# Kernel tuning notes

Measured on AMD Instinct MI355X. Metric: run time of the kernel, lower is better.

The kernel has to match this reference:

```python
import jax, jax.numpy as jnp
from jax import lax
import numpy as np

D_MODEL = 1024
BATCH = 8
SEQ = 4096
DEPTH = 2

D_MIX = D_MODEL
N_MIXERS = 4
G_WIDTH = D_MIX // N_MIXERS
HEAD_DIM = 64
N_GROUP_HEADS = G_WIDTH // HEAD_DIM
D_FF = 2816
RMS_EPS = 1e-6
POOL_WINDOWS = (2, 4, 8, 16)
POOL_CH = G_WIDTH // len(POOL_WINDOWS)
RWKV_HEADS = N_GROUP_HEADS
RWKV_N = HEAD_DIM
RWKV_W_RANK = 64
RWKV_A_RANK = 32
RWKV_G_RANK = 64
RWKV_SIZES = (G_WIDTH, G_WIDTH, G_WIDTH, RWKV_W_RANK, RWKV_A_RANK, RWKV_G_RANK)
RWKV_COLS = sum(RWKV_SIZES)
RWKV_LN_EPS = 64e-5
NSA_HEADS = N_GROUP_HEADS
NSA_CMP_LEN = 32
NSA_CMP_STRIDE = 16
NSA_CMP_HIDDEN = 128
NSA_SEL_BLOCK = 64
NSA_TOP_N = 16
NSA_WINDOW = 512
NSA_QBLK = 64
NSA_FORCE_BONUS = 1e4
NSA_NEG = -1e9
NSA_SIZES = (G_WIDTH,) + (HEAD_DIM,) * 6 + (3 * NSA_HEADS,)
NSA_COLS = sum(NSA_SIZES)
CONV_WIDTH = 3
CONV_COLS = 3 * G_WIDTH
P_SIZES = (G_WIDTH, RWKV_COLS, NSA_COLS, CONV_COLS)
P_TOTAL = sum(P_SIZES)


def _splits(sizes):
    return [int(s) for s in np.cumsum(sizes)[:-1]]


def rms_norm(x, g, eps=RMS_EPS):
    xf = x.astype(jnp.float32)
    y = xf * lax.rsqrt(jnp.mean(xf * xf, axis=-1, keepdims=True) + eps)
    return (y * g.astype(jnp.float32)).astype(x.dtype)


def swiglu_ffn(x, g, w_gate, w_up, w_down):
    h = rms_norm(x, g)
    return (jax.nn.silu(h @ w_gate) * (h @ w_up)) @ w_down


def token_shift(u):
    return jnp.pad(u, ((0, 0), (1, 0), (0, 0)))[:, :-1]


def alibi_slopes(h):
    return 2.0 ** (-8.0 * jnp.arange(1, h + 1, dtype=jnp.float32) / h)


def pool_mixer(u, pool_w, pool_scale):
    B, S, _ = u.shape
    c = jnp.pad(jnp.cumsum(u.astype(jnp.float32), axis=1), ((0, 0), (1, 0), (0, 0)))
    t = jnp.arange(S)
    outs = []
    for gi, w in enumerate(POOL_WINDOWS):
        sl = slice(gi * POOL_CH, (gi + 1) * POOL_CH)
        lo = jnp.maximum(t + 1 - w, 0)
        total = c[:, 1:, sl] - c[:, lo, sl]
        cnt = (t + 1 - lo).astype(jnp.float32)[None, :, None]
        outs.append(total / cnt)
    pooled = jnp.stack(outs, axis=2).astype(u.dtype)
    ug = u.reshape(B, S, len(POOL_WINDOWS), POOL_CH)
    y = jnp.einsum('bsgc,gcd->bsgd', pooled - ug, pool_w).reshape(B, S, G_WIDTH)
    return y * pool_scale


def _rwkv_step(state, inp):
    r_t, k_t, v_t, w_t, kk_t, akk_t = inp
    sa = jnp.einsum('bhvk,bhk->bhv', state, kk_t)
    state = (state * w_t[:, :, None, :]
             - sa[..., None] * akk_t[:, :, None, :]
             + v_t[..., None] * k_t[:, :, None, :])
    y = jnp.einsum('bhvk,bhk->bhv', state, r_t)
    return state, y


def rwkv7_mixer(p, mu, w0, w_up, a0, a_up, g_up, k_k, k_a, r_k, ln_w, ln_b):
    B, S, _ = p.shape
    H, N = RWKV_HEADS, RWKV_N
    p = p + mu * (token_shift(p) - p)
    r, k, v, wd, ad, gd = jnp.split(p, _splits(RWKV_SIZES), axis=-1)
    w = (w0 + jnp.tanh(wd) @ w_up).astype(jnp.float32)
    decay = jnp.exp(-jnp.exp(-jax.nn.softplus(-w) - 0.5))
    a = jax.nn.sigmoid(a0 + ad @ a_up)
    g = jax.nn.sigmoid(gd) @ g_up
    kk = (k * k_k).reshape(B, S, H, N).astype(jnp.float32)
    kk = kk * lax.rsqrt(jnp.maximum(jnp.sum(kk * kk, axis=-1, keepdims=True), 1e-24))
    k = k * (1 + (a - 1) * k_a)

    def heads(z):
        return z.reshape(B, S, H, N).astype(jnp.float32)

    r_h, k_h, v_h, a_h = heads(r), heads(k), heads(v), heads(a)
    xs = tuple(jnp.swapaxes(z, 0, 1) for z in (r_h, k_h, v_h, heads(decay), kk, kk * a_h))
    state0 = jnp.zeros((B, H, N, N), jnp.float32)
    _, ys = lax.scan(_rwkv_step, state0, xs)
    y = jnp.swapaxes(ys, 0, 1)
    mean = jnp.mean(y, axis=-1, keepdims=True)
    var = jnp.mean(jnp.square(y - mean), axis=-1, keepdims=True)
    y = ((y - mean) * lax.rsqrt(var + RWKV_LN_EPS)).reshape(B, S, G_WIDTH) * ln_w + ln_b
    bonus = jnp.sum(r_h * k_h * r_k, axis=-1, keepdims=True) * v_h
    out = (y + bonus.reshape(B, S, G_WIDTH)) * g
    return out.astype(p.dtype)


def nsa_mixer(p, q_norm_w, k_norm_w, cmp_pos, cmp_k_w1, cmp_k_w2, cmp_v_w1, cmp_v_w2):
    B, S, _ = p.shape
    H, Dh = NSA_HEADS, HEAD_DIM
    q, kc, vc, ksl, vsl, kwn, vwn, gates = jnp.split(p, _splits(NSA_SIZES), axis=-1)
    q = rms_norm(q.reshape(B, S, H, Dh), q_norm_w)
    scale = Dh ** -0.5
    slopes = alibi_slopes(H)
    t = jnp.arange(S)

    n_cmp = (S - NSA_CMP_LEN) // NSA_CMP_STRIDE + 1
    cmp_start = jnp.arange(n_cmp) * NSA_CMP_STRIDE
    idx = cmp_start[:, None] + jnp.arange(NSA_CMP_LEN)[None]

    def compress(u, w1, w2):
        blocks = u[:, idx] + cmp_pos
        return jax.nn.gelu(blocks.reshape(B, n_cmp, NSA_CMP_LEN * Dh) @ w1) @ w2

    k_cmp = rms_norm(compress(kc, cmp_k_w1, cmp_k_w2), k_norm_w[0])
    v_cmp = compress(vc, cmp_v_w1, cmp_v_w2)
    blk_end = cmp_start + NSA_CMP_LEN - 1
    dist = (t[:, None] - blk_end[None]).astype(jnp.float32)
    valid = dist >= 0
    s = jnp.einsum('bshd,bnd->bhsn', q, k_cmp).astype(jnp.float32) * scale - slopes[:, None, None] * dist
    s = jnp.where(valid, s, NSA_NEG)
    p_cmp = jax.nn.softmax(s, axis=-1) * valid
    o_cmp = jnp.einsum('bhsn,bnd->bshd', p_cmp.astype(v_cmp.dtype), v_cmp)

    n_sel = S // NSA_SEL_BLOCK
    n_top = min(NSA_TOP_N, n_sel)
    sel_start = jnp.arange(n_sel) * NSA_SEL_BLOCK
    overlap = ((cmp_start[:, None] <= sel_start[None] + NSA_SEL_BLOCK - 1)
               & (blk_end[:, None] >= sel_start[None])).astype(jnp.float32)
    imp = jnp.einsum('bhsn,nj->bsj', p_cmp, overlap)
    cur = t // NSA_SEL_BLOCK
    j = jnp.arange(n_sel)
    sel_ok = j[None] <= cur[:, None]
    forced = (j[None] == 0) | (j[None] == cur[:, None]) | (j[None] == cur[:, None] - 1)
    imp = jnp.where(sel_ok, imp + jnp.where(forced, NSA_FORCE_BONUS, 0.0), -1.0)
    _, sel_idx = lax.top_k(imp, n_top)

    k_sel_blocks = rms_norm(ksl, k_norm_w[1]).reshape(B, n_sel, NSA_SEL_BLOCK, Dh)
    v_sel_blocks = vsl.reshape(B, n_sel, NSA_SEL_BLOCK, Dh)
    pad = ((0, 0), (NSA_WINDOW, 0), (0, 0))
    k_win_p = jnp.pad(rms_norm(kwn, k_norm_w[2]), pad)
    v_win_p = jnp.pad(vwn, pad)

    n_qb = S // NSA_QBLK
    q_b = q.reshape(B, n_qb, NSA_QBLK, H, Dh).transpose(1, 0, 2, 3, 4)
    idx_b = sel_idx.reshape(B, n_qb, NSA_QBLK, n_top).transpose(1, 0, 2, 3)
    win_len = NSA_WINDOW + NSA_QBLK

    def block_fn(args):
        i, q_i, idx_i = args
        t_i = i * NSA_QBLK + jnp.arange(NSA_QBLK)
        k_g = jax.vmap(lambda kb, ib: kb[ib])(k_sel_blocks, idx_i)
        v_g = jax.vmap(lambda vb, ib: vb[ib])(v_sel_blocks, idx_i)
        pos = idx_i[..., None] * NSA_SEL_BLOCK + jnp.arange(NSA_SEL_BLOCK)
        d = (t_i[None, :, None, None] - pos).astype(jnp.float32)
        ss = (jnp.einsum('bqhd,bqnkd->bhqnk', q_i, k_g).astype(jnp.float32) * scale
              - slopes[None, :, None, None, None] * d[:, None])
        ss = jnp.where((d >= 0)[:, None], ss, NSA_NEG).reshape(B, H, NSA_QBLK, n_top * NSA_SEL_BLOCK)
        ps = jax.nn.softmax(ss, axis=-1).reshape(B, H, NSA_QBLK, n_top, NSA_SEL_BLOCK)
        o_sel = jnp.einsum('bhqnk,bqnkd->bqhd', ps.astype(v_g.dtype), v_g)
        kw_i = lax.dynamic_slice_in_dim(k_win_p, i * NSA_QBLK, win_len, axis=1)
        vw_i = lax.dynamic_slice_in_dim(v_win_p, i * NSA_QBLK, win_len, axis=1)
        s_pos = i * NSA_QBLK - NSA_WINDOW + jnp.arange(win_len)
        dw = (t_i[:, None] - s_pos[None]).astype(jnp.float32)
        okw = (dw >= 0) & (dw < NSA_WINDOW) & (s_pos[None] >= 0)
        sw = (jnp.einsum('bqhd,bkd->bhqk', q_i, kw_i).astype(jnp.float32) * scale
              - slopes[None, :, None, None] * dw[None, None])
        sw = jnp.where(okw, sw, NSA_NEG)
        pw = jax.nn.softmax(sw, axis=-1)
        o_win = jnp.einsum('bhqk,bkd->bqhd', pw.astype(vw_i.dtype), vw_i)
        return o_sel, o_win

    o_sel, o_win = lax.map(block_fn, (jnp.arange(n_qb), q_b, idx_b))
    o_sel = o_sel.transpose(1, 0, 2, 3, 4).reshape(B, S, H, Dh)
    o_win = o_win.transpose(1, 0, 2, 3, 4).reshape(B, S, H, Dh)
    gt = jax.nn.sigmoid(gates).reshape(B, S, H, 3)
    out = gt[..., 0:1] * o_cmp + gt[..., 1:2] * o_sel + gt[..., 2:3] * o_win
    return out.reshape(B, S, G_WIDTH)


def short_conv_mixer(p, conv_w):
    u, b, c = jnp.split(p, 3, axis=-1)
    z = c * u
    S = z.shape[1]
    zp = jnp.pad(z, ((0, 0), (CONV_WIDTH - 1, 0), (0, 0)))
    y = conv_w[0] * zp[:, 0:S]
    for jw in range(1, CONV_WIDTH):
        y = y + conv_w[jw] * zp[:, jw:jw + S]
    return b * y


def setup_inputs(seed: int = 0) -> dict:
    key = jax.random.key(seed)
    keys = iter(jax.random.split(key, 48))
    f32 = jnp.float32

    def nrm(shape, scale):
        return scale * jax.random.normal(next(keys), shape, f32)

    def gain(shape):
        return 1.0 + nrm(shape, 0.02)

    def unif(shape, lo, hi):
        return jax.random.uniform(next(keys), shape, f32, lo, hi)

    L, D, F, G, Dh = DEPTH, D_MODEL, D_FF, G_WIDTH, HEAD_DIM
    cmp_in = NSA_CMP_LEN * Dh
    return {
        "x": nrm((BATCH, SEQ, D), 1.0),
        "ffn1_norm": gain((L, D)),
        "ffn1_w_gate": nrm((L, D, F), D ** -0.5),
        "ffn1_w_up": nrm((L, D, F), D ** -0.5),
        "ffn1_w_down": nrm((L, F, D), F ** -0.5),
        "mix_norm": gain((L, D)),
        "w_in": nrm((L, D, P_TOTAL), D ** -0.5),
        "pool_w": nrm((L, len(POOL_WINDOWS), POOL_CH, POOL_CH), POOL_CH ** -0.5),
        "pool_scale": 1.0 + nrm((L, G), 0.1),
        "rwkv_mu": unif((L, RWKV_COLS), 0.0, 1.0),
        "rwkv_w0": unif((L, G), -6.0, -1.0),
        "rwkv_w_up": nrm((L, RWKV_W_RANK, G), 0.1 * RWKV_W_RANK ** -0.5),
        "rwkv_a0": nrm((L, G), 0.3),
        "rwkv_a_up": nrm((L, RWKV_A_RANK, G), 0.1 * RWKV_A_RANK ** -0.5),
# ... rest of the reference not shown
```

## Files before the change

kernel.hip:

```cpp
#include <hip/hip_runtime.h>
#include <hip/hip_cooperative_groups.h>
#include <cstdio>
#include <cstdint>
namespace cg = cooperative_groups;
#ifndef MK_COOP
#define MK_COOP 1
#endif
namespace pg8 {
#define PG8_LAS __attribute__((address_space(3)))
typedef unsigned short bf16_t;
typedef short bf16x8 __attribute__((ext_vector_type(8)));
typedef float f32x4 __attribute__((ext_vector_type(4)));
typedef unsigned u32x4 __attribute__((ext_vector_type(4)));
constexpr int BM = 256, BK = 64, HALF = 128, HTB = HALF * BK * 2  , STAGE_BYTES = 8 * HTB, NXCD = 8, WGM = 8;

__host__ __device__ __forceinline__ int lds_byte(int r, int c) { const int st = (r >> 4) * 2 + (c >> 5), rr = r & 15, cc = c & 31, ob = rr * 64 + cc * 2; return st * 1024 + (ob ^ (((ob >> 9) & 1) << 5)); }
__host__ __device__ __forceinline__ void stage_rc(int b, int& R, int& C) { const int st = b / 1024, sb = b % 1024, swz = sb ^ (((sb >> 9) & 1) << 5); R = (st >> 1) * 16 + swz / 64; C = (st & 1) * 32 + (swz % 64) / 2; }
__host__ __device__ __forceinline__ int perm32(int rho) { const int n = rho >> 4, i = rho & 15; return 8 * (i >> 2) + 4 * n + (i & 3); }

struct Unit { int pm, pn; };
struct Gemm { const bf16_t* A; const bf16_t* Bt; int M, N, K; };

struct StaticOrder {
    int nM, nN, nwg, G, c;
// ... 361 lines not shown
    else if ((r -= I_GU) < I_GU) { W = a.in[31] + (size_t)l * D * FF; K = D; N = FF; WT = (bf16_t*)(wb + WO_F2); kind = 1; gain = a.in[29] + l * D; }
    else if ((r -= I_GU) < I_DN) { W = a.in[32] + (size_t)l * D * FF; K = FF; N = D; WT = (bf16_t*)(wb + WO_D2); kind = 2; }
    else if ((r -= I_DN) < I_IN) { W = a.in[6] + (size_t)l * D * PT; K = D; N = PT; WT = (bf16_t*)(wb + WO_IN); kind = 3; gain = a.in[5] + l * D; }
    else if ((r -= I_IN) < I_OUT) { W = a.in[28] + (size_t)l * D * D; K = D; N = D; WT = (bf16_t*)(wb + WO_OUT); kind = 2; }
    else if ((r -= I_OUT) < I_C) { W = a.in[23] + (size_t)l * 2048 * 128; K = 2048; N = 128; WT = (bf16_t*)(wb + WO_CK); kind = 2; }
    else { r -= I_C; W = a.in[25] + (size_t)l * 2048 * 128; K = 2048; N = 128; WT = (bf16_t*)(wb + WO_CV); kind = 2; }
    const int nblk = (N + 31) >> 5, kb = r / nblk, nb = r - kb * nblk;
    d.W = W; d.gain = gain; d.WT = WT; d.K = K; d.N = N; d.kind = kind; d.k0 = 64 * kb; d.n0 = 32 * nb;
}
__device__ __forceinline__ void tr_load(const TrDesc& d, int lane, f32x4 (&v)[8]) {
    const int q4 = lane & 7, kr = lane >> 3, nn = d.n0 + 4 * q4, nc = nn < d.N ? nn : d.N - 4;
#pragma unroll
    for (int i = 0; i < 8; ++i) { const int kk = d.k0 + 8 * i + kr; f32x4 x = __builtin_nontemporal_load((const f32x4*)(d.W + (size_t)kk * d.N + nc));
        if (d.gain) x = x * d.gain[kk];
        if (nn >= d.N) x = (f32x4){0.f, 0.f, 0.f, 0.f};
        v[i] = x; }
}
__device__ __forceinline__ void tr_store(const TrDesc& d, int lane, const f32x4 (&v)[8], LAS float* scr) {
    { const int q4 = lane & 7, kr = lane >> 3;
#pragma unroll
      for (int i = 0; i < 8; ++i) { LAS float* p = scr + (8 * i + kr) * 33 + 4 * q4; p[0] = v[i][0]; p[1] = v[i][1]; p[2] = v[i][2]; p[3] = v[i][3]; } }
    LDS_WAIT();
    const int c = lane & 7;
#pragma unroll
    for (int j = 0; j < 4; ++j) { const int nl = (lane >> 3) + 8 * j, n = d.n0 + nl; const LAS float* s = scr + (8 * c) * 33 + nl;
        u32x4 o; o.x = pk2(s[0 * 33], s[1 * 33]); o.y = pk2(s[2 * 33], s[3 * 33]); o.z = pk2(s[4 * 33], s[5 * 33]); o.w = pk2(s[6 * 33], s[7 * 33]);
        if (n < d.N) *(u32x4*)(d.WT + (size_t)rowmap(d.kind, n) * d.K + d.k0 + 8 * c) = o; }
    LDS_WAIT();
}
__device__ __forceinline__ void prologue(const Args& a, LAS unsigned char* lds, int tid, int lane, int wave, int G, int bid, int rep) {
    LAS float* scr = (LAS float*)(lds + wave * 16384);
    const int gw = bid * 8 + wave, NGW = G * 8;
    if (bid == 0 && rep == 0 && tid < 64) ((unsigned*)(a.ws + WS_CTL))[tid * 64] = 0u;
    if (bid == 0 && tid < 33) ((const float**)(a.ws + WS_TAB))[tid] = a.in[tid];
    {
        constexpr int I_TOTAL = 2 * (4 * 16 * 88 + 2 * 44 * 32 + 16 * 82 + 16 * 32 + 2 * 32 * 4);
        TrDesc dc{}, dn{}; f32x4 vc[8] = {}, vn[8] = {};
        int it = gw;
        if (it < I_TOTAL) { tr_desc(a, it, dc); tr_load(dc, lane, vc); }
        while (it < I_TOTAL) {
            const int itn = it + NGW;
            if (itn < I_TOTAL) { tr_desc(a, itn, dn); tr_load(dn, lane, vn); }
            tr_store(dc, lane, vc, scr);
            dc = dn;
#pragma unroll
            for (int i = 0; i < 8; ++i) vc[i] = vn[i];
            it = itn;
        }
    }
    {
        const float* x = a.in[0]; bf16_t* XB = (bf16_t*)(a.ws + WS_XB); float* ssq = (float*)(a.ws + WS_SSQ);
#pragma unroll 4
        for (int m = gw; m < T; m += NGW) {
            const f32x4* xr = (const f32x4*)(x + (size_t)m * D) + 2 * lane; u32x4* brow = (u32x4*)(XB + (size_t)m * D) + lane;
#pragma unroll
            for (int j = 0; j < 2; ++j) { const f32x4 v0 = __builtin_nontemporal_load(xr + 128 * j), v1 = __builtin_nontemporal_load(xr + 128 * j + 1);
                u32x4 w; w.x = pk2(v0[0], v0[1]); w.y = pk2(v0[2], v0[3]); w.z = pk2(v1[0], v1[1]); w.w = pk2(v1[2], v1[3]); brow[64 * j] = w;
                float ss = ((v0[0] * v0[0] + v0[1] * v0[1]) + (v0[2] * v0[2] + v0[3] * v0[3])) + ((v1[0] * v1[0] + v1[1] * v1[1]) + (v1[2] * v1[2] + v1[3] * v1[3])); ss = red8(ss);
                if ((lane & 7) == 0) ssq[(size_t)m * 16 + 8 * j + (lane >> 3)] = ss; }
        }
    }
    for (int e = bid * 512 + tid; e < 2 * 73728; e += G * 512) {
        const int l = e / 73728; int r = e - l * 73728; bf16_t* img = (bf16_t*)(a.ws + WS_IMG + (size_t)l * IMG_LSTRIDE);
        if (r < 16384) { const int k = r >> 8, n = r & 255, np = ((n & ~63) + 16 * (2 * ((n & 63) >> 5) + ((n >> 2) & 1)) + 4 * ((n >> 3) & 3) + (n & 3)); img[IMG_RW / 2 + np * 72 + k] = (bf16_t)f2bf(a.in[11][l * 16384 + r]); continue; } r -= 16384;
        if (r < 8192) { const int k = r >> 8, n = r & 255, np = ((n & ~63) + 16 * (2 * ((n & 63) >> 5) + ((n >> 2) & 1)) + 4 * ((n >> 3) & 3) + (n & 3)); img[IMG_RW / 2 + 18432 + np * 40 + k] = (bf16_t)f2bf(a.in[13][l * 8192 + r]); continue; } r -= 8192;
        if (r < 16384) { const int k = r >> 8, n = r & 255, np = ((n & ~63) + 16 * (2 * ((n & 63) >> 5) + ((n >> 2) & 1)) + 4 * ((n >> 3) & 3) + (n & 3)); img[IMG_RW / 2 + 28672 + np * 72 + k] = (bf16_t)f2bf(a.in[14][l * 16384 + r]); continue; } r -= 16384;
        if (r < 16384) { const int g = r >> 12, c = (r >> 6) & 63, d = r & 63, dp = (d & 32) + 16 * ((d >> 2) & 1) + 4 * ((d >> 3) & 3) + (d & 3); img[IMG_POOL / 2 + (g * 64 + dp) * 72 + c] = (bf16_t)f2bf(a.in[7][l * 16384 + r]); continue; } r -= 16384;
        { const int kv = r >> 13, j = (r >> 6) & 127, d = r & 63; img[IMG_W2 / 2 + (kv * 64 + d) * 136 + j] = (bf16_t)f2bf((kv ? a.in[26] : a.in[24])[l * 8192 + (r & 8191)]); }
    }
    __syncthreads();
    for (int task = bid; task < 256; task += G) {
        const int l = task >> 7, kv = (task >> 6) & 1, part = task & 63;
        const float* pos = a.in[22] + l * 2048; const float* w1 = (kv ? a.in[25] : a.in[23]) + (size_t)l * 2048 * 128;
        const int j = tid & 127, sub = tid >> 7; float s = 0.f;
#pragma unroll
        for (int i = 0; i < 8; ++i) { const int ii = part * 32 + sub * 8 + i; s += pos[ii] * w1[(size_t)ii * 128 + j]; }
        LAS float* red = (LAS float*)lds;
        __syncthreads(); red[tid] = s; __syncthreads();
        if (tid < 128) ((float*)(a.ws + WS_CBP))[((l * 2 + kv) * 64 + part) * 128 + tid] = (red[tid] + red[tid + 128]) + (red[tid + 256] + red[tid + 384]);
    }
    __syncthreads();
}
__device__ __forceinline__ void pool_phase(const Args& a, int l, LAS unsigned char* lds, int tid, int lane, int wave, int G, int bid) {
    const bf16_t* P = (const bf16_t*)(a.ws + WS_P); bf16_t* Y = (bf16_t*)(a.ws + WS_Y);
    LAS bf16_t* U = (LAS bf16_t*)lds;
    LAS bf16_t* Dm = (LAS bf16_t*)(lds + 40960);
    LAS bf16_t* Wt = (LAS bf16_t*)(lds + 40960 + 33792);
    const float* pw = INTAB(a)[7] + l * 16384; const float* psc = INTAB(a)[8] + l * 256;
    { const u32x4* img = (const u32x4*)(a.ws + WS_IMG + (size_t)l * IMG_LSTRIDE + IMG_POOL); u32x4 r[5];
#pragma unroll
      for (int i = 0; i < 5; ++i) { const int q = tid + 512 * i; r[i] = img[q < 2304 ? q : 2303]; }
#pragma unroll
      for (int i = 0; i < 5; ++i) { const int q = tid + 512 * i; if (q < 2304) *(LAS u32x4*)((LAS unsigned char*)Wt + q * 16) = r[i]; } }
    for (int tile = bid; tile < T / 64; tile += G) {
        const int t0 = tile * 64, s0 = t0 & (SEQ - 1);
        __syncthreads();
        { u32x4 rr[5];
#pragma unroll
          for (int i = 0; i < 5; ++i) { const int pc = tid + 512 * i, r = pc >> 5, c8 = pc & 31, s = s0 - 16 + r; const int rowc = s >= 0 ? t0 - 16 + r : t0;
              rr[i] = *(const u32x4*)(P + (size_t)rowc * PLD + PC_A + c8 * 8); if (s < 0) rr[i] = (u32x4){0u, 0u, 0u, 0u}; }
#pragma unroll
          for (int i = 0; i < 5; ++i) { const int pc = tid + 512 * i, r = pc >> 5, c8 = pc & 31; *(LAS u32x4*)(U + r * 256 + c8 * 8) = rr[i]; } }
        __syncthreads();
        { const int c = tid & 255, half = tid >> 8, wlen = 2 << (c >> 6), tk0 = half * 32;
          float sum = 0.f;
          for (int jj = 1; jj < wlen; ++jj) sum += bf2f(U[(tk0 + 16 - jj) * 256 + c]);
#pragma unroll 8
          for (int tk = tk0; tk < tk0 + 32; ++tk) { const int r = tk + 16, s = s0 + tk, cnt = (s + 1 < wlen) ? s + 1 : wlen;
              const float cur = bf2f(U[r * 256 + c]), old = bf2f(U[(r - wlen + 1) * 256 + c]); sum += cur;
              Dm[tk * 264 + c] = (bf16_t)f2bf(sum * __builtin_amdgcn_rcpf((float)cnt) - cur); sum -= old; } }
        __syncthreads();
        { const int g = wave >> 1, n0 = (wave & 1) * 32;
            for (int mt = 0; mt < 4; ++mt) {
                const f32x4 z = (f32x4){0.f, 0.f, 0.f, 0.f};
                const f32x4 a0 = mma16(Dm + 16 * mt * 264 + g * 64, 264, Wt + (g * 64 + n0) * 72, 72, 64, lane, z), a1 = mma16(Dm + 16 * mt * 264 + g * 64, 264, Wt + (g * 64 + n0 + 16) * 72, 72, 64, lane, z);
                const int tok = 16 * mt + (lane & 15), col = g * 64 + n0 + 8 * (lane >> 4); const f32x4 s0v = *(const f32x4*)(psc + col), s1v = *(const f32x4*)(psc + col + 4);
                u32x4 w; w.x = pk2(a0[0] * s0v[0], a0[1] * s0v[1]); w.y = pk2(a0[2] * s0v[2], a0[3] * s0v[3]); w.z = pk2(a1[0] * s1v[0], a1[1] * s1v[1]); w.w = pk2(a1[2] * s1v[2], a1[3] * s1v[3]);
                *(u32x4*)(Y + (size_t)(t0 + tok) * D + col) = w; } }
    }
    __syncthreads();
}
__device__ __forceinline__ void unpack8(const u32x4 v, float (&f)[8]) {
    f[0] = bf_lo(v.x); f[1] = bf_hi(v.x); f[2] = bf_lo(v.y); f[3] = bf_hi(v.y); f[4] = bf_lo(v.z); f[5] = bf_hi(v.z); f[6] = bf_lo(v.w); f[7] = bf_hi(v.w);
}
__device__ __forceinline__ void conv_phase(const Args& a, int l, int tid, int G, int bid) {
    const bf16_t* __restrict__ P = (const bf16_t*)(a.ws + WS_P); bf16_t* __restrict__ Y = (bf16_t*)(a.ws + WS_Y);
    const float* __restrict__ cw = INTAB(a)[27] + l * 768;
    const int ch = (tid & 31) * 8;
    float w0[8], w1[8], w2[8];
#pragma unroll
    for (int e = 0; e < 8; ++e) { w0[e] = cw[ch + e]; w1[e] = cw[256 + ch + e]; w2[e] = cw[512 + ch + e]; }
#pragma unroll 4
    for (int t = bid * 16 + (tid >> 5); t < T; t += G * 16) {
        const int s = t & (SEQ - 1);
        const bf16_t* pr = P + (size_t)t * PLD;
        const u32x4 z4 = (u32x4){0u, 0u, 0u, 0u};
        const u32x4 u0 = *(const u32x4*)(pr + PC_U + ch), c0 = *(const u32x4*)(pr + PC_CC + ch), b0 = *(const u32x4*)(pr + PC_BB + ch);
        const bf16_t* pr1 = s >= 1 ? pr - PLD : pr; const bf16_t* pr2 = s >= 2 ? pr - 2 * PLD : pr;
        u32x4 u1 = *(const u32x4*)(pr1 + PC_U + ch), c1 = *(const u32x4*)(pr1 + PC_CC + ch), u2 = *(const u32x4*)(pr2 + PC_U + ch), c2 = *(const u32x4*)(pr2 + PC_CC + ch);
        if (s < 1) { u1 = z4; c1 = z4; } if (s < 2) { u2 = z4; c2 = z4; }
        float fu0[8], fc0[8], fb0[8], fu1[8], fc1[8], fu2[8], fc2[8], o[8];
        unpack8(u0, fu0); unpack8(c0, fc0); unpack8(b0, fb0); unpack8(u1, fu1); unpack8(c1, fc1); unpack8(u2, fu2); unpack8(c2, fc2);
#pragma unroll
        for (int e = 0; e < 8; ++e) o[e] = fb0[e] * (w0[e] * (fc2[e] * fu2[e]) + w1[e] * (fc1[e] * fu1[e]) + w2[e] * (fc0[e] * fu0[e]));
        u32x4 w; w.x = pk2(o[0], o[1]); w.y = pk2(o[2], o[3]); w.z = pk2(o[4], o[5]); w.w = pk2(o[6], o[7]);
        *(u32x4*)(Y + (size_t)t * D + 768 + ch) = w;
    }
}
__device__ __forceinline__ void rwkv_prep_phase(const Args& a, int l, LAS unsigned char* lds, int tid, int lane, int wave, int G, int bid) {
    const bf16_t* __restrict__ P = (const bf16_t*)(a.ws + WS_P);
    LAS bf16_t* WU = (LAS bf16_t*)lds;
    LAS bf16_t* AU = (LAS bf16_t*)(lds + 36864);
    LAS bf16_t* GU = (LAS bf16_t*)(lds + 57344);
    LAS bf16_t* Tw = (LAS bf16_t*)(lds + 94208);
    LAS bf16_t* Ta = (LAS bf16_t*)(lds + 103424);
    LAS bf16_t* Tg = (LAS bf16_t*)(lds + 108544);
    LAS float* WT7 = (LAS float*)(lds + 117760);
    const float* mu = INTAB(a)[9] + l * 928; const float* w0 = INTAB(a)[10] + l * 256; const float* wup = INTAB(a)[11] + l * 64 * 256; const float* a0 = INTAB(a)[12] + l * 256;
    const float* aup = INTAB(a)[13] + l * 32 * 256; const float* gup = INTAB(a)[14] + l * 64 * 256; const float* kkw = INTAB(a)[15] + l * 256; const float* kaw = INTAB(a)[16] + l * 256;
    bf16_t* __restrict__ Ro = (bf16_t*)(a.ws + WS_R); bf16_t* __restrict__ Ko = (bf16_t*)(a.ws + WS_K); bf16_t* __restrict__ Vo = (bf16_t*)(a.ws + WS_V); bf16_t* __restrict__ KKo = (bf16_t*)(a.ws + WS_KK);
    bf16_t* __restrict__ AKKo = (bf16_t*)(a.ws + WS_AKK); bf16_t* __restrict__ Go = (bf16_t*)(a.ws + WS_GG); float* __restrict__ DECo = (float*)(a.ws + WS_DEC);
    { const u32x4* img = (const u32x4*)(a.ws + WS_IMG + (size_t)l * IMG_LSTRIDE + IMG_RW); u32x4 r[12];
#pragma unroll
      for (int i = 0; i < 12; ++i) { const int q = tid + 512 * i; r[i] = img[q < 5888 ? q : 5887]; }
#pragma unroll
      for (int i = 0; i < 12; ++i) { const int q = tid + 512 * i; if (q < 5888) *(LAS u32x4*)(lds + q * 16) = r[i]; } }
    for (int e = tid; e < 7 * 256; e += 512) { const int v = e >> 8, c = e & 255; WT7[e] = v == 0 ? mu[c] : v == 1 ? mu[256 + c] : v == 2 ? mu[512 + c] : v == 3 ? w0[c] : v == 4 ? a0[c] : v == 5 ? kkw[c] : kaw[c]; }
    for (int tile = bid; tile < T / 64; tile += G) {
        const int t0 = tile * 64, s0 = t0 & (SEQ - 1);
        __syncthreads();
        { u32x4 cu[3], pv[3];
// ... 103 lines not shown
#pragma unroll
      for (int i = 0; i < 5; ++i) { const int q = tid + 512 * i; r[i] = img[q < 2176 ? q : 2175]; }
#pragma unroll
      for (int i = 0; i < 5; ++i) { const int q = tid + 512 * i; if (q < 2176) *(LAS u32x4*)((LAS unsigned char*)W2 + q * 16) = r[i]; } }
    if (tid < 256) { const int kv = tid >> 7, j = tid & 127; const float* cb = (const float*)(a.ws + WS_CBP) + ((l * 2 + kv) * 64) * 128 + j; float s = 0.f;
#pragma unroll 16
        for (int p = 0; p < 64; ++p) s += cb[p * 128]; BI[tid] = s; }
    for (int unit = bid; unit < 256; unit += G) {
        const int b = unit >> 5, grp = (unit >> 1) & 15, kv = unit & 1, sbase = 256 * grp;
        __syncthreads();
        { u32x4 rr[5];
#pragma unroll
          for (int i = 0; i < 5; ++i) { int pc = tid + 512 * i; pc = pc < 2176 ? pc : 2175; const int r = pc >> 3, c8 = pc & 7, sx = sbase + r; const int sc_ = sx < SEQ ? sx : SEQ - 1;
              rr[i] = *(const u32x4*)(P + (size_t)(b * SEQ + sc_) * PLD + (kv ? PC_VC : PC_KC) + c8 * 8); if (sx >= SEQ) rr[i] = (u32x4){0u, 0u, 0u, 0u}; }
#pragma unroll
          for (int i = 0; i < 5; ++i) { const int pc = tid + 512 * i; if (pc < 2176) { const int r = pc >> 3, c8 = pc & 7; *(LAS u32x4*)(KC + r * 72 + c8 * 8) = rr[i]; } } }
        __syncthreads();
        { const int nt = wave;
            const LAS bf16_t* ap = KC + 16 * (lane & 15) * 72 + 8 * (lane >> 4);
            const bf16_t* bp = (kv ? WCV : WCK) + (size_t)(nt * 16 + (lane & 15)) * 2048 + 8 * (lane >> 4);
            f32x4 acc = (f32x4){0.f, 0.f, 0.f, 0.f};
#pragma unroll 16
            for (int j = 0; j < 32; ++j) {
                const bf16x8 a0 = *(const LAS bf16x8*)(ap + j * 72), a1 = *(const LAS bf16x8*)(ap + j * 72 + 32);
                const bf16x8 b0 = *(const bf16x8*)(bp + j * 64), b1 = *(const bf16x8*)(bp + j * 64 + 32);
                acc = __builtin_amdgcn_mfma_f32_16x16x32_bf16(b0, a0, acc, 0, 0, 0);
                acc = __builtin_amdgcn_mfma_f32_16x16x32_bf16(b1, a1, acc, 0, 0, 0);
            }
            const int m = lane & 15, col = nt * 16 + 4 * (lane >> 4);
            float hv[4];
#pragma unroll
            for (int i = 0; i < 4; ++i) hv[i] = gelu_tanh(acc[i] + BI[kv * 128 + col + i]);
            u32x2 w; w.x = pk2(hv[0], hv[1]); w.y = pk2(hv[2], hv[3]);
            *(LAS u32x2*)(HK + m * 136 + col) = w;
        }
        __syncthreads();
        if (wave < 4) { const int nt2 = wave;
          const f32x4 acc = mma16(HK, 136, W2 + (kv * 64 + nt2 * 16) * 136, 136, 128, lane, (f32x4){0.f, 0.f, 0.f, 0.f});
          const int m = lane & 15, d0 = nt2 * 16 + 4 * (lane >> 4), n = 16 * grp + m;
          if (kv == 1) { u32x2 w; w.x = pk2(acc[0], acc[1]); w.y = pk2(acc[2], acc[3]); *(u32x2*)(VCMP + (size_t)(b * 256 + n) * 64 + d0) = w; }
          else *(LAS f32x4*)(OK + m * 64 + d0) = acc; }
        __syncthreads();
        if (kv == 0 && tid < 256) { const int m = tid >> 4, sub = tid & 15; const f32x4 v = *(const LAS f32x4*)(OK + m * 64 + sub * 4);
            float ss = (v[0] * v[0] + v[1] * v[1]) + (v[2] * v[2] + v[3] * v[3]); ss = red16(ss);
            const float rs = rsqrtf(ss * (1.0f / 64.0f) + 1e-6f); const float* nw = knw + sub * 4;
            u32x2 w; w.x = pk2(v[0] * rs * nw[0], v[1] * rs * nw[1]); w.y = pk2(v[2] * rs * nw[2], v[3] * rs * nw[3]);
            *(u32x2*)(KCMP + (size_t)(b * 256 + 16 * grp + m) * 64 + sub * 4) = w; }
    }
    __syncthreads();
}
constexpr int SC_CH = 32, SC_STEP = 336;
__device__ __forceinline__ void scan_phase(const Args& a, LAS unsigned char* lds, int tid, int lane, int wave, int G, int bid) {
    LAS float* OP = (LAS float*)lds;
    LAS float* YB = (LAS float*)(lds + 2 * SC_CH * SC_STEP * 4);
    const bf16_t* Rr = (const bf16_t*)(a.ws + WS_R); const bf16_t* Kr = (const bf16_t*)(a.ws + WS_K); const bf16_t* Vr = (const bf16_t*)(a.ws + WS_V);
    const bf16_t* KKr = (const bf16_t*)(a.ws + WS_KK); const bf16_t* AKKr = (const bf16_t*)(a.ws + WS_AKK); const float* DECr = (const float*)(a.ws + WS_DEC);
    float* YR = (float*)(a.ws + WS_YR);
    for (int unit = bid; unit < 128; unit += G) {
        const int b = unit >> 4, h = (unit >> 2) & 3, v0 = (unit & 3) * 16;
        const size_t tb = (size_t)b * SEQ;
        const int pst = (tid & 255) >> 3, pg8 = tid & 7, dst_ = tid >> 4, dg4 = tid & 15, vst = (tid & 63) >> 1, vhalf = tid & 1;
        const bf16_t* srcA = ((tid & 256) ? AKKr : KKr) + (tb + pst) * 256 + h * 64 + pg8 * 8;
        const bf16_t* srcB = ((tid & 256) ? Rr : Kr) + (tb + pst) * 256 + h * 64 + pg8 * 8;
        const float* srcD = DECr + (tb + dst_) * 256 + h * 64 + dg4 * 4;
        const bf16_t* srcV = Vr + (tb + vst) * 256 + h * 64 + v0 + vhalf * 8;
        const int ldA = pst * SC_STEP + ((tid & 256) ? 64 : 0) + pg8 * 8, ldB = pst * SC_STEP + ((tid & 256) ? 256 : 192) + pg8 * 8, ldD = dst_ * SC_STEP + 128 + dg4 * 4, ldV = vst * SC_STEP + 320 + vhalf * 8;
        u32x4 rA, rB, rV = (u32x4){0u, 0u, 0u, 0u}; f32x4 rD;
#define SCAN_ISSUE(CH) do { const size_t co = (size_t)(CH) * SC_CH * 256; rA = *(const u32x4*)(srcA + co); rB = *(const u32x4*)(srcB + co); rD = *(const f32x4*)(srcD + co); if (tid < 64) rV = *(const u32x4*)(srcV + co); } while (0)
#define SCAN_PUT8(dst, v) do { *(LAS f32x4*)(dst) = (f32x4){bf_lo((v).x), bf_hi((v).x), bf_lo((v).y), bf_hi((v).y)}; *(LAS f32x4*)((dst) + 4) = (f32x4){bf_lo((v).z), bf_hi((v).z), bf_lo((v).w), bf_hi((v).w)}; } while (0)
        typedef float f32x2 __attribute__((ext_vector_type(2)));
        f32x2 Sa = (f32x2){0.f, 0.f}, Sb = (f32x2){0.f, 0.f};
        const int lr = lane >> 4, c = lane & 15, row = 4 * wave + lr;
        SCAN_ISSUE(0);
        __syncthreads();
        for (int ch = 0; ch < SEQ / SC_CH; ++ch) {
            LAS float* buf = OP + (ch & 1) * SC_CH * SC_STEP;
            SCAN_PUT8(buf + ldA, rA); SCAN_PUT8(buf + ldB, rB); *(LAS f32x4*)(buf + ldD) = rD; if (tid < 64) SCAN_PUT8(buf + ldV, rV);
            __syncthreads();
            if (ch + 1 < SEQ / SC_CH) SCAN_ISSUE(ch + 1);
            if (wave < 4) {
                float yk = 0.f;
                const LAS float* op0 = buf + 4 * c; const LAS float* ov0 = buf + 320 + row;
                f32x4 nkk = *(const LAS f32x4*)(op0), nak = *(const LAS f32x4*)(op0 + 64), nw = *(const LAS f32x4*)(op0 + 128), nk = *(const LAS f32x4*)(op0 + 192), nr = *(const LAS f32x4*)(op0 + 256); float nvv = ov0[0];
#pragma unroll 1
                for (int og = 0; og < 4; ++og) {
                    const LAS float* opb = op0 + og * 8 * SC_STEP; const LAS float* ovb = ov0 + og * 8 * SC_STEP;
                    const int cm = c - 8 * (og & 1);
#pragma unroll
                    for (int i = 0; i < 8; ++i) {
                        const f32x4 kk4 = nkk, ak4 = nak, w4 = nw, k4 = nk, r4 = nr; const float vv = nvv;
                        { const int nx = (i < 7) ? (i + 1) : (og < 3 ? 8 : 7); const LAS float* on = opb + nx * SC_STEP;
                          nkk = *(const LAS f32x4*)(on); nak = *(const LAS f32x4*)(on + 64); nw = *(const LAS f32x4*)(on + 128); nk = *(const LAS f32x4*)(on + 192); nr = *(const LAS f32x4*)(on + 256); nvv = ovb[nx * SC_STEP]; }
                        f32x2 t = Sa * (f32x2){kk4[0], kk4[1]}; t = __builtin_elementwise_fma(Sb, (f32x2){kk4[2], kk4[3]}, t);
                        float sa = t.x + t.y;
                        sa = allred16_dpp(sa);
                        const f32x2 nsa2 = (f32x2){-sa, -sa}, vv2 = (f32x2){vv, vv};
                        f32x2 ua = vv2 * (f32x2){k4[0], k4[1]}, ub = vv2 * (f32x2){k4[2], k4[3]};
                        ua = __builtin_elementwise_fma(nsa2, (f32x2){ak4[0], ak4[1]}, ua); ub = __builtin_elementwise_fma(nsa2, (f32x2){ak4[2], ak4[3]}, ub);
                        Sa = __builtin_elementwise_fma(Sa, (f32x2){w4[0], w4[1]}, ua); Sb = __builtin_elementwise_fma(Sb, (f32x2){w4[2], w4[3]}, ub);
                        f32x2 yy = Sa * (f32x2){r4[0], r4[1]}; yy = __builtin_elementwise_fma(Sb, (f32x2){r4[2], r4[3]}, yy);
                        float y = yy.x + yy.y;
                        y = allred16_dpp(y);
                        yk = (cm == i) ? y : yk;
                    }
                    if (og & 1) YB[((og >> 1) * 16 + c) * 16 + row] = yk;
                }
            }
            __syncthreads();
            { const int st = tid >> 4, r = tid & 15; YR[(tb + ch * SC_CH + st) * 256 + h * 64 + v0 + r] = YB[st * 16 + r]; }
        }
        __syncthreads();
    }
}
__device__ __forceinline__ void rwkv_out_phase(const Args& a, int l, int tid, int G, int bid) {
    const float* __restrict__ YR = (const float*)(a.ws + WS_YR); bf16_t* __restrict__ Y = (bf16_t*)(a.ws + WS_Y);
    const bf16_t* __restrict__ Rr = (const bf16_t*)(a.ws + WS_R); const bf16_t* __restrict__ Kr = (const bf16_t*)(a.ws + WS_K); const bf16_t* __restrict__ Vr = (const bf16_t*)(a.ws + WS_V); const bf16_t* __restrict__ Gr = (const bf16_t*)(a.ws + WS_GG);
    const float* rk = INTAB(a)[17] + l * 256; const float* lw = INTAB(a)[18] + l * 256; const float* lb = INTAB(a)[19] + l * 256;
    const int sub = tid & 7, c0 = ((tid >> 3) & 3) * 64 + sub * 8;
    const f32x4 rk0 = *(const f32x4*)(rk + c0), rk1 = *(const f32x4*)(rk + c0 + 4), lw0 = *(const f32x4*)(lw + c0), lw1 = *(const f32x4*)(lw + c0 + 4), lb0 = *(const f32x4*)(lb + c0), lb1 = *(const f32x4*)(lb + c0 + 4);
#pragma unroll 4
    for (int t = bid * 16 + (tid >> 5); t < T; t += G * 16) {
        const size_t o = (size_t)t * 256 + c0;
        const f32x4 y0 = *(const f32x4*)(YR + o), y1 = *(const f32x4*)(YR + o + 4);
        const u32x4 r4 = *(const u32x4*)(Rr + o), k4 = *(const u32x4*)(Kr + o), v4 = *(const u32x4*)(Vr + o), g4 = *(const u32x4*)(Gr + o);
        const float mean = red8(((y0[0] + y0[1]) + (y0[2] + y0[3])) + ((y1[0] + y1[1]) + (y1[2] + y1[3]))) * (1.0f / 64.0f);
        const f32x4 d0 = y0 - mean, d1 = y1 - mean;
        const float var = red8(((d0[0] * d0[0] + d0[1] * d0[1]) + (d0[2] * d0[2] + d0[3] * d0[3])) + ((d1[0] * d1[0] + d1[1] * d1[1]) + (d1[2] * d1[2] + d1[3] * d1[3]))) * (1.0f / 64.0f);
        const float rstd = rsqrtf(var + 64e-5f);
        float r[8], k[8], v[8], g[8]; unpack8(r4, r); unpack8(k4, k); unpack8(v4, v); unpack8(g4, g);
        float bs = 0.f;
#pragma unroll
        for (int i = 0; i < 8; ++i) bs += r[i] * k[i] * (i < 4 ? rk0[i & 3] : rk1[i & 3]);
        bs = red8(bs);
        float ov[8];
#pragma unroll
        for (int i = 0; i < 8; ++i) { const float dd = i < 4 ? d0[i & 3] : d1[i & 3], lwv = i < 4 ? lw0[i & 3] : lw1[i & 3], lbv = i < 4 ? lb0[i & 3] : lb1[i & 3]; ov[i] = (dd * rstd * lwv + lbv + bs * v[i]) * g[i]; }
        u32x4 w; w.x = pk2(ov[0], ov[1]); w.y = pk2(ov[2], ov[3]); w.z = pk2(ov[4], ov[5]); w.w = pk2(ov[6], ov[7]);
        *(u32x4*)(Y + (size_t)t * D + 256 + c0) = w;
    }
}
constexpr float LOG2E = 1.4426950408889634f;
constexpr int NSA_KV = 64 * 72, NSA_VS = 76, NSA_BUF = NSA_KV + 64 * NSA_VS;
template <int MODE>
__device__ __forceinline__ void attn_tiles(unsigned long long tmask, const bf16_t* __restrict__ Ksrc, const bf16_t* __restrict__ Vsrc, LAS bf16_t* KVB, LAS float* IMPh,
                                           const bf16x8 (&qf)[2][2], float (&lrow)[2], f32x4 (&o)[2][4], const unsigned long long (&selm)[2],
                                           int qi, int qbase, float slope2, float bnd, int tid, int lane, int wave) {
    const int fr = lane & 15, fq = lane >> 4;
    const int key = tid >> 3, part = tid & 7;
    if (!tmask) return;
    const u32x4 zz = (u32x4){0u, 0u, 0u, 0u};
    u32x4 k0 = zz, v0 = zz, k1 = zz, v1 = zz;
    unsigned long long lm = tmask;
#define NSA_LOAD(KR, VR) do { const int j_ = __builtin_ctzll(lm); lm &= lm - 1; KR = *(const u32x4*)(Ksrc + (size_t)(64 * j_ + key) * 64 + part * 8); VR = *(const u32x4*)(Vsrc + (size_t)(64 * j_ + key) * 64 + part * 8); } while (0)
#define NSA_PUT(BUF) do { LAS bf16_t* kt_ = KVB + (BUF) * NSA_BUF; *(LAS u32x4*)(kt_ + key * 72 + part * 8) = k0; LAS bf16_t* vp = kt_ + NSA_KV + (part * 8) * NSA_VS + key; \
        vp[0 * NSA_VS] = (bf16_t)(v0.x & 0xffffu); vp[1 * NSA_VS] = (bf16_t)(v0.x >> 16); vp[2 * NSA_VS] = (bf16_t)(v0.y & 0xffffu); vp[3 * NSA_VS] = (bf16_t)(v0.y >> 16); \
        vp[4 * NSA_VS] = (bf16_t)(v0.z & 0xffffu); vp[5 * NSA_VS] = (bf16_t)(v0.z >> 16); vp[6 * NSA_VS] = (bf16_t)(v0.w & 0xffffu); vp[7 * NSA_VS] = (bf16_t)(v0.w >> 16); } while (0)
    NSA_LOAD(k0, v0);
    if (lm) NSA_LOAD(k1, v1);
    __syncthreads();
    NSA_PUT(0); k0 = k1; v0 = v1;
    if (lm) NSA_LOAD(k1, v1);
    __syncthreads();
    int cur = 0;
    for (;;) {
        const int j = __builtin_ctzll(tmask); tmask &= tmask - 1;
        if (tmask) { NSA_PUT(cur ^ 1); k0 = k1; v0 = v1; if (lm) NSA_LOAD(k1, v1); }
        const LAS bf16_t* KT = KVB + cur * NSA_BUF; const LAS bf16_t* VT = KT + NSA_KV;
        constexpr int DM = (MODE == 1) ? 16 : 1;
        const float sl = slope2 * (float)DM;
        int dbase[2]; float c0[2];
#pragma unroll
        for (int mt = 0; mt < 2; ++mt) { const int sq = 64 * qi + qbase + 16 * mt + fr;
            dbase[mt] = (MODE == 1) ? sq - 31 - 1024 * j - 64 * fq : sq - 64 * j - 4 * fq;
            c0[mt] = -slope2 * (float)dbase[mt] - bnd;
            if (MODE == 2) { if (((selm[mt] >> j) & 1ull) == 0ull) c0[mt] = -1e30f; } }
        f32x4 st[2][4];
#pragma unroll
        for (int nt = 0; nt < 4; ++nt) {
            const bf16x8 k0 = *(const LAS bf16x8*)(KT + (16 * nt + fr) * 72 + 8 * fq), k1 = *(const LAS bf16x8*)(KT + (16 * nt + fr) * 72 + 32 + 8 * fq);
#pragma unroll
            for (int mt = 0; mt < 2; ++mt) {
                const f32x4 ini = (f32x4){fmaf(sl, (float)(16 * nt), c0[mt]), fmaf(sl, (float)(16 * nt + 1), c0[mt]), fmaf(sl, (float)(16 * nt + 2), c0[mt]), fmaf(sl, (float)(16 * nt + 3), c0[mt])};
                f32x4 s = __builtin_amdgcn_mfma_f32_16x16x32_bf16(k0, qf[mt][0], ini, 0, 0, 0);
                st[mt][nt] = __builtin_amdgcn_mfma_f32_16x16x32_bf16(k1, qf[mt][1], s, 0, 0, 0);
            }
        }
        const bool boundary = (MODE == 1) || (j == qi) || (MODE == 3 && j == qi - 8);
#pragma unroll
        for (int mt = 0; mt < 2; ++mt) {
            float ls = 0.f;
            if (boundary) {
#pragma unroll
                for (int nt = 0; nt < 4; ++nt)
#pragma unroll
                    for (int i = 0; i < 4; ++i) { const int dist = dbase[mt] - DM * (16 * nt + i);
                        bool valid = dist >= 0; if (MODE == 3) valid = valid && (dist < 512);
                        const float p = valid ? __builtin_amdgcn_exp2f(st[mt][nt][i]) : 0.f; st[mt][nt][i] = p; ls += p; }
            } else {
#pragma unroll
                for (int nt = 0; nt < 4; ++nt)
#pragma unroll
                    for (int i = 0; i < 4; ++i) { const float p = __builtin_amdgcn_exp2f(st[mt][nt][i]); st[mt][nt][i] = p; ls += p; }
            }
            lrow[mt] += ls;
            if (MODE == 1) {
                LAS float* ir = IMPh + (qbase + 16 * mt + fr) * 65;
#pragma unroll
                for (int nt = 0; nt < 4; ++nt) { const int jj = 16 * j + 4 * nt + fq; const f32x4 p = st[mt][nt];
                    const float c1 = (p[0] + p[1]) + (p[2] + p[3]), c2 = p[3];
                    if (c1 != 0.f) { atomicAdd((float*)(ir + jj), c1); if (jj + 1 < 64 && c2 != 0.f) atomicAdd((float*)(ir + jj + 1), c2); } }
            }
        }
#pragma unroll
        for (int ks = 0; ks < 2; ++ks) {
            bf16x8 pb[2];
#pragma unroll
            for (int mt = 0; mt < 2; ++mt) { u32x4 w; const f32x4 pa = st[mt][2 * ks], pc = st[mt][2 * ks + 1];
                w.x = pk2(pa[0], pa[1]); w.y = pk2(pa[2], pa[3]); w.z = pk2(pc[0], pc[1]); w.w = pk2(pc[2], pc[3]); pb[mt] = __builtin_bit_cast(bf16x8, w); }
#pragma unroll
            for (int dt = 0; dt < 4; ++dt) {
                const u32x2 lo = *(const LAS u32x2*)(VT + (16 * dt + fr) * NSA_VS + 32 * ks + 4 * fq), hi = *(const LAS u32x2*)(VT + (16 * dt + fr) * NSA_VS + 32 * ks + 16 + 4 * fq);
                const bf16x8 vf = __builtin_bit_cast(bf16x8, ((u32x4){lo.x, lo.y, hi.x, hi.y}));
#pragma unroll
                for (int mt = 0; mt < 2; ++mt) o[mt][dt] = __builtin_amdgcn_mfma_f32_16x16x32_bf16(vf, pb[mt], o[mt][dt], 0, 0, 0);
            }
        }
        if (!tmask) break;
        __syncthreads();
        cur ^= 1;
    }
#undef NSA_LOAD
#undef NSA_PUT
}
__device__ __forceinline__ float wave_max64(float v) {
#pragma unroll
    for (int o = 1; o < 64; o <<= 1) v = fmaxf(v, __shfl_xor(v, o));
    return v;
}
__device__ __forceinline__ void nsa_unit(const Args& a, int l, int b, int qi, LAS unsigned char* lds, int tid, int lane, int wave) {
    LAS bf16_t* KVB = (LAS bf16_t*)lds;
    LAS float* IMP = (LAS float*)(lds + 37888);
    LAS unsigned long long* SELM = (LAS unsigned long long*)(lds + 104448);
    LAS float* INVL = (LAS float*)(lds + 105024);
    const bf16_t* QN = (const bf16_t*)(a.ws + WS_QN); const float* GATES = (const float*)(a.ws + WS_GATES); bf16_t* Y = (bf16_t*)(a.ws + WS_Y);
    const int fr = lane & 15, fq = lane >> 4, h = wave >> 1, qbase = (wave & 1) * 32;
    const size_t t0 = (size_t)b * SEQ + 64 * qi;
    const float slope2 = LOG2E * exp2f(-2.0f * (float)(h + 1));
    const float qmx = wave_max64(fabsf(INTAB(a)[20][l * 64 + lane]));
    const float bnd0 = 11.72f * qmx * wave_max64(fabsf(INTAB(a)[21][l * 192 + lane])), bnd1 = 11.72f * qmx * wave_max64(fabsf(INTAB(a)[21][l * 192 + 64 + lane])), bnd2 = 11.72f * qmx * wave_max64(fabsf(INTAB(a)[21][l * 192 + 128 + lane]));
    bf16x8 qf[2][2]; float gate[2][3];
#pragma unroll
    for (int mt = 0; mt < 2; ++mt) { const size_t t = t0 + qbase + 16 * mt + fr;
#pragma unroll
        for (int ks = 0; ks < 2; ++ks) qf[mt][ks] = *(const bf16x8*)(QN + t * 256 + h * 64 + 32 * ks + 8 * fq);
#pragma unroll
        for (int br = 0; br < 3; ++br) gate[mt][br] = GATES[t * 12 + h * 3 + br]; }
    for (int e = tid; e < 4 * 64 * 65; e += 512) IMP[e] = 0.f;
    f32x4 o[2][4]; LAS f32x4* OACC = (LAS f32x4*)IMP + tid; float lrow[2]; unsigned long long selm[2] = {0ull, 0ull};
    const f32x4 z4 = (f32x4){0.f, 0.f, 0.f, 0.f};
#pragma unroll
    for (int mt = 0; mt < 2; ++mt)
#pragma unroll
        for (int dt = 0; dt < 4; ++dt) o[mt][dt] = z4;
    const bf16_t* KC = (const bf16_t*)(a.ws + WS_KCMP) + (size_t)b * 256 * 64; const bf16_t* VC = (const bf16_t*)(a.ws + WS_VCMP) + (size_t)b * 256 * 64;
    const int ncmp = (4 * qi + 2) / 64 + 1; const unsigned long long cmask = (1ull << ncmp) - 1ull;
    lrow[0] = lrow[1] = 0.f;
    attn_tiles<1>(cmask, KC, VC, KVB, IMP + h * (64 * 65), qf, lrow, o, selm, qi, qbase, slope2, bnd0, tid, lane, wave);
#pragma unroll
    for (int mt = 0; mt < 2; ++mt) { float lt = lrow[mt]; lt += __shfl_xor(lt, 16); lt += __shfl_xor(lt, 32); const float il = lt > 0.f ? 1.0f / lt : 0.f;
        if (fq == 0) INVL[h * 64 + qbase + 16 * mt + fr] = il;
#pragma unroll
        for (int dt = 0; dt < 4; ++dt) o[mt][dt] = o[mt][dt] * (gate[mt][0] * il); }
    __syncthreads();
    {
        unsigned long long uni = 0ull;
        for (int qq = 0; qq < 8; ++qq) { const int q = wave * 8 + qq, j = lane;
            const float v = (IMP[q * 65 + j] * INVL[q] + IMP[4160 + q * 65 + j] * INVL[64 + q]) + (IMP[8320 + q * 65 + j] * INVL[128 + q] + IMP[12480 + q * 65 + j] * INVL[192 + q]);
            const bool forced = (j == 0) || (j == qi) || (j == qi - 1);
// ... 147 lines not shown
```

Before: 4.138 ms.

## Skip inactive NSA selection blocks per wave and restructure scan and pool stores

Several independent changes. Each wave in NSA selection mode now skips the score and PV MFMAs for a key block when none of its query rows selected it. The RWKV scan stages V as float into a separate LDS buffer and processes 16-step halves with a select-by-FMA accumulate. The pool mixer's output projection now computes one 16-column tile per MFMA call, with a matching unpermuted weight image. The x-to-bf16 conversion switches to 4x16-byte loads per lane. These aim to cut wasted MFMA work and LDS traffic, at the cost of narrower stores and a wave-level ballot per block.

```diff
diff --git a/kernel.hip b/kernel.hip
--- a/kernel.hip
+++ b/kernel.hip
@@ -437,12 +437,11 @@
         const float* x = a.in[0]; bf16_t* XB = (bf16_t*)(a.ws + WS_XB); float* ssq = (float*)(a.ws + WS_SSQ);
 #pragma unroll 4
         for (int m = gw; m < T; m += NGW) {
-            const f32x4* xr = (const f32x4*)(x + (size_t)m * D) + 2 * lane; u32x4* brow = (u32x4*)(XB + (size_t)m * D) + lane;
-#pragma unroll
-            for (int j = 0; j < 2; ++j) { const f32x4 v0 = __builtin_nontemporal_load(xr + 128 * j), v1 = __builtin_nontemporal_load(xr + 128 * j + 1);
-                u32x4 w; w.x = pk2(v0[0], v0[1]); w.y = pk2(v0[2], v0[3]); w.z = pk2(v1[0], v1[1]); w.w = pk2(v1[2], v1[3]); brow[64 * j] = w;
-                float ss = ((v0[0] * v0[0] + v0[1] * v0[1]) + (v0[2] * v0[2] + v0[3] * v0[3])) + ((v1[0] * v1[0] + v1[1] * v1[1]) + (v1[2] * v1[2] + v1[3] * v1[3])); ss = red8(ss);
-                if ((lane & 7) == 0) ssq[(size_t)m * 16 + 8 * j + (lane >> 3)] = ss; }
+            const f32x4* xr = (const f32x4*)(x + (size_t)m * D) + lane; u32x2* brow = (u32x2*)(XB + (size_t)m * D) + lane;
+#pragma unroll
+            for (int j = 0; j < 4; ++j) { const f32x4 v = __builtin_nontemporal_load(xr + 64 * j); u32x2 w; w.x = pk2(v[0], v[1]); w.y = pk2(v[2], v[3]); brow[64 * j] = w;
+                float ss = (v[0] * v[0] + v[1] * v[1]) + (v[2] * v[2] + v[3] * v[3]); ss = red16(ss);
+                if ((lane & 15) == 0) ssq[(size_t)m * 16 + 4 * j + (lane >> 4)] = ss; }
         }
     }
     for (int e = bid * 512 + tid; e < 2 * 73728; e += G * 512) {
@@ -450,7 +449,7 @@
         if (r < 16384) { const int k = r >> 8, n = r & 255, np = ((n & ~63) + 16 * (2 * ((n & 63) >> 5) + ((n >> 2) & 1)) + 4 * ((n >> 3) & 3) + (n & 3)); img[IMG_RW / 2 + np * 72 + k] = (bf16_t)f2bf(a.in[11][l * 16384 + r]); continue; } r -= 16384;
         if (r < 8192) { const int k = r >> 8, n = r & 255, np = ((n & ~63) + 16 * (2 * ((n & 63) >> 5) + ((n >> 2) & 1)) + 4 * ((n >> 3) & 3) + (n & 3)); img[IMG_RW / 2 + 18432 + np * 40 + k] = (bf16_t)f2bf(a.in[13][l * 8192 + r]); continue; } r -= 8192;
         if (r < 16384) { const int k = r >> 8, n = r & 255, np = ((n & ~63) + 16 * (2 * ((n & 63) >> 5) + ((n >> 2) & 1)) + 4 * ((n >> 3) & 3) + (n & 3)); img[IMG_RW / 2 + 28672 + np * 72 + k] = (bf16_t)f2bf(a.in[14][l * 16384 + r]); continue; } r -= 16384;
-        if (r < 16384) { const int g = r >> 12, c = (r >> 6) & 63, d = r & 63, dp = (d & 32) + 16 * ((d >> 2) & 1) + 4 * ((d >> 3) & 3) + (d & 3); img[IMG_POOL / 2 + (g * 64 + dp) * 72 + c] = (bf16_t)f2bf(a.in[7][l * 16384 + r]); continue; } r -= 16384;
+        if (r < 16384) { const int g = r >> 12, c = (r >> 6) & 63, d = r & 63; img[IMG_POOL / 2 + (g * 64 + d) * 72 + c] = (bf16_t)f2bf(a.in[7][l * 16384 + r]); continue; } r -= 16384;
         { const int kv = r >> 13, j = (r >> 6) & 127, d = r & 63; img[IMG_W2 / 2 + (kv * 64 + d) * 136 + j] = (bf16_t)f2bf((kv ? a.in[26] : a.in[24])[l * 8192 + (r & 8191)]); }
     }
     __syncthreads();
@@ -495,13 +494,13 @@
               const float cur = bf2f(U[r * 256 + c]), old = bf2f(U[(r - wlen + 1) * 256 + c]); sum += cur;
               Dm[tk * 264 + c] = (bf16_t)f2bf(sum * __builtin_amdgcn_rcpf((float)cnt) - cur); sum -= old; } }
         __syncthreads();
-        { const int g = wave >> 1, n0 = (wave & 1) * 32;
+#pragma unroll
+        for (int x = 0; x < 2; ++x) { const int nt = 2 * wave + x, g = nt >> 2;
             for (int mt = 0; mt < 4; ++mt) {
-                const f32x4 z = (f32x4){0.f, 0.f, 0.f, 0.f};
-                const f32x4 a0 = mma16(Dm + 16 * mt * 264 + g * 64, 264, Wt + (g * 64 + n0) * 72, 72, 64, lane, z), a1 = mma16(Dm + 16 * mt * 264 + g * 64, 264, Wt + (g * 64 + n0 + 16) * 72, 72, 64, lane, z);
-                const int tok = 16 * mt + (lane & 15), col = g * 64 + n0 + 8 * (lane >> 4); const f32x4 s0v = *(const f32x4*)(psc + col), s1v = *(const f32x4*)(psc + col + 4);
-                u32x4 w; w.x = pk2(a0[0] * s0v[0], a0[1] * s0v[1]); w.y = pk2(a0[2] * s0v[2], a0[3] * s0v[3]); w.z = pk2(a1[0] * s1v[0], a1[1] * s1v[1]); w.w = pk2(a1[2] * s1v[2], a1[3] * s1v[3]);
-                *(u32x4*)(Y + (size_t)(t0 + tok) * D + col) = w; } }
+                f32x4 acc = mma16(Dm + 16 * mt * 264 + g * 64, 264, Wt + (g * 64 + (nt & 3) * 16) * 72, 72, 64, lane, (f32x4){0.f, 0.f, 0.f, 0.f});
+                const int tok = 16 * mt + (lane & 15), col = 16 * nt + 4 * (lane >> 4); const f32x4 sc = *(const f32x4*)(psc + col);
+                u32x2 w; w.x = pk2(acc[0] * sc[0], acc[1] * sc[1]); w.y = pk2(acc[2] * sc[2], acc[3] * sc[3]);
+                *(u32x2*)(Y + (size_t)(t0 + tok) * D + col) = w; } }
     }
     __syncthreads();
 }
@@ -711,7 +710,8 @@
 constexpr int SC_CH = 32, SC_STEP = 336;
 __device__ __forceinline__ void scan_phase(const Args& a, LAS unsigned char* lds, int tid, int lane, int wave, int G, int bid) {
     LAS float* OP = (LAS float*)lds;
-    LAS float* YB = (LAS float*)(lds + 2 * SC_CH * SC_STEP * 4);
+    LAS float* VV = (LAS float*)(lds + 2 * SC_CH * SC_STEP * 4);
+    LAS float* YB = VV + 2 * 512;
     const bf16_t* Rr = (const bf16_t*)(a.ws + WS_R); const bf16_t* Kr = (const bf16_t*)(a.ws + WS_K); const bf16_t* Vr = (const bf16_t*)(a.ws + WS_V);
     const bf16_t* KKr = (const bf16_t*)(a.ws + WS_KK); const bf16_t* AKKr = (const bf16_t*)(a.ws + WS_AKK); const float* DECr = (const float*)(a.ws + WS_DEC);
     float* YR = (float*)(a.ws + WS_YR);
@@ -730,26 +730,33 @@
         typedef float f32x2 __attribute__((ext_vector_type(2)));
         f32x2 Sa = (f32x2){0.f, 0.f}, Sb = (f32x2){0.f, 0.f};
         const int lr = lane >> 4, c = lane & 15, row = 4 * wave + lr;
+        float wsel[16];
+#pragma unroll
+        for (int q = 0; q < 16; ++q) wsel[q] = (c == q) ? 1.0f : 0.0f;
         SCAN_ISSUE(0);
         __syncthreads();
         for (int ch = 0; ch < SEQ / SC_CH; ++ch) {
             LAS float* buf = OP + (ch & 1) * SC_CH * SC_STEP;
-            SCAN_PUT8(buf + ldA, rA); SCAN_PUT8(buf + ldB, rB); *(LAS f32x4*)(buf + ldD) = rD; if (tid < 64) SCAN_PUT8(buf + ldV, rV);
+            SCAN_PUT8(buf + ldA, rA); SCAN_PUT8(buf + ldB, rB); *(LAS f32x4*)(buf + ldD) = rD; if (tid < 64) { LAS float* vd = VV + (ch & 1) * 512 + (vst >> 2) * 64 + (vhalf * 8) * 4 + (vst & 3); vd[0] = bf_lo(rV.x); vd[4] = bf_hi(rV.x); vd[8] = bf_lo(rV.y); vd[12] = bf_hi(rV.y); vd[16] = bf_lo(rV.z); vd[20] = bf_hi(rV.z); vd[24] = bf_lo(rV.w); vd[28] = bf_hi(rV.w); }
             __syncthreads();
             if (ch + 1 < SEQ / SC_CH) SCAN_ISSUE(ch + 1);
             if (wave < 4) {
-                float yk = 0.f;
-                const LAS float* op0 = buf + 4 * c; const LAS float* ov0 = buf + 320 + row;
-                f32x4 nkk = *(const LAS f32x4*)(op0), nak = *(const LAS f32x4*)(op0 + 64), nw = *(const LAS f32x4*)(op0 + 128), nk = *(const LAS f32x4*)(op0 + 192), nr = *(const LAS f32x4*)(op0 + 256); float nvv = ov0[0];
+                const LAS float* op0 = buf + 4 * c; const LAS float* vv0 = VV + (ch & 1) * 512 + row * 4;
+                f32x4 nkk = *(const LAS f32x4*)(op0), nak = *(const LAS f32x4*)(op0 + 64), nw = *(const LAS f32x4*)(op0 + 128), nk = *(const LAS f32x4*)(op0 + 192), nr = *(const LAS f32x4*)(op0 + 256);
+                f32x4 nv[4] = {*(const LAS f32x4*)(vv0), *(const LAS f32x4*)(vv0 + 64), *(const LAS f32x4*)(vv0 + 128), *(const LAS f32x4*)(vv0 + 192)};
 #pragma unroll 1
-                for (int og = 0; og < 4; ++og) {
-                    const LAS float* opb = op0 + og * 8 * SC_STEP; const LAS float* ovb = ov0 + og * 8 * SC_STEP;
-                    const int cm = c - 8 * (og & 1);
-#pragma unroll
-                    for (int i = 0; i < 8; ++i) {
-                        const f32x4 kk4 = nkk, ak4 = nak, w4 = nw, k4 = nk, r4 = nr; const float vv = nvv;
-                        { const int nx = (i < 7) ? (i + 1) : (og < 3 ? 8 : 7); const LAS float* on = opb + nx * SC_STEP;
-                          nkk = *(const LAS f32x4*)(on); nak = *(const LAS f32x4*)(on + 64); nw = *(const LAS f32x4*)(on + 128); nk = *(const LAS f32x4*)(on + 192); nr = *(const LAS f32x4*)(on + 256); nvv = ovb[nx * SC_STEP]; }
+                for (int oh = 0; oh < 2; ++oh) {
+                    const LAS float* opb = op0 + oh * 16 * SC_STEP;
+                    const f32x4 vq[4] = {nv[0], nv[1], nv[2], nv[3]};
+                    { const int ohn = oh < 1 ? 1 : 1;
+#pragma unroll
+                      for (int q = 0; q < 4; ++q) nv[q] = *(const LAS f32x4*)(vv0 + (ohn * 4 + q) * 64); }
+                    float yk = 0.f;
+#pragma unroll
+                    for (int i = 0; i < 16; ++i) {
+                        const f32x4 kk4 = nkk, ak4 = nak, w4 = nw, k4 = nk, r4 = nr; const float vv = vq[i >> 2][i & 3];
+                        { const int nx = (i < 15) ? (i + 1) : (oh < 1 ? 16 : 15); const LAS float* on = opb + nx * SC_STEP;
+                          nkk = *(const LAS f32x4*)(on); nak = *(const LAS f32x4*)(on + 64); nw = *(const LAS f32x4*)(on + 128); nk = *(const LAS f32x4*)(on + 192); nr = *(const LAS f32x4*)(on + 256); }
                         f32x2 t = Sa * (f32x2){kk4[0], kk4[1]}; t = __builtin_elementwise_fma(Sb, (f32x2){kk4[2], kk4[3]}, t);
                         float sa = t.x + t.y;
                         sa = allred16_dpp(sa);
@@ -760,9 +767,9 @@
                         f32x2 yy = Sa * (f32x2){r4[0], r4[1]}; yy = __builtin_elementwise_fma(Sb, (f32x2){r4[2], r4[3]}, yy);
                         float y = yy.x + yy.y;
                         y = allred16_dpp(y);
-                        yk = (cm == i) ? y : yk;
+                        yk = fmaf(wsel[i], y, yk);
                     }
-                    if (og & 1) YB[((og >> 1) * 16 + c) * 16 + row] = yk;
+                    YB[(oh * 16 + c) * 16 + row] = yk;
                 }
             }
             __syncthreads();
@@ -825,6 +832,8 @@
         const int j = __builtin_ctzll(tmask); tmask &= tmask - 1;
         if (tmask) { NSA_PUT(cur ^ 1); k0 = k1; v0 = v1; if (lm) NSA_LOAD(k1, v1); }
         const LAS bf16_t* KT = KVB + cur * NSA_BUF; const LAS bf16_t* VT = KT + NSA_KV;
+        const bool wave_active = (MODE != 2) || (__ballot((((selm[0] | selm[1]) >> j) & 1ull) != 0ull) != 0ull);
+        if (wave_active) {
         constexpr int DM = (MODE == 1) ? 16 : 1;
         const float sl = slope2 * (float)DM;
         int dbase[2]; float c0[2];
@@ -883,6 +892,7 @@
 #pragma unroll
                 for (int mt = 0; mt < 2; ++mt) o[mt][dt] = __builtin_amdgcn_mfma_f32_16x16x32_bf16(vf, pb[mt], o[mt][dt], 0, 0, 0);
             }
+        }
         }
         if (!tmask) break;
         __syncthreads();
```

Result: no change. 4.083 ms (-1.3%).
